# Kernel tuning notes

Measured on AMD Instinct MI355X. Metric: run time of the kernel, lower is better.

The kernel has to match this reference:

```python
import jax
import jax.numpy as jnp
from jax import lax
import numpy as np

D_MODEL = 1024
BATCH = 8
SEQ = 2048
DEPTH = 4
DEC_BATCH = 128
DEC_SEQ = 8

F32 = jnp.float32
N_MIXERS = 3
N_A = (DEPTH + 2) // N_MIXERS
N_B = (DEPTH + 1) // N_MIXERS
N_C = DEPTH // N_MIXERS
EXPAND = 2
BRANCH = EXPAND * D_MODEL
CONV_W = 4
EPS = 1e-6

LRU_WIDTH = BRANCH
LRU_BLOCKS = 8
LRU_BLOCK = LRU_WIDTH // LRU_BLOCKS
LRU_C = 8.0

SSD_HEAD_DIM = 64
SSD_HEADS = BRANCH // SSD_HEAD_DIM
SSD_STATE = 128
SSD_GROUPS = 8
SSD_CONV_DIM = BRANCH + 2 * SSD_GROUPS * SSD_STATE
SSD_CHUNK = 128

HGRN_KEY_DIM = 128
HGRN_HEADS = BRANCH // HGRN_KEY_DIM
HGRN_VAL_DIM = BRANCH // HGRN_HEADS
HGRN_CHUNK = 16

N_MEM = 256
X_HEADS = 4
X_HEAD_DIM = D_MODEL // X_HEADS


def rms_norm(x, g):
    xf = x.astype(F32)
    y = xf * lax.rsqrt(jnp.mean(xf * xf, axis=-1, keepdims=True) + EPS)
    return (y * g.astype(F32)).astype(x.dtype)


def causal_conv(u, state, w, b):
    L = u.shape[1]
    uu = jnp.concatenate([state.astype(u.dtype), u], axis=1)
    y = b + w[0] * uu[:, 0:L]
    for k in range(1, CONV_W):
        y = y + w[k] * uu[:, k:k + L]
    return y, uu[:, L:]


def linear_scan(a, b):
    def combine(left, right):
        a_l, b_l = left
        a_r, b_r = right
        return a_l * a_r, a_r * b_l + b_r
    _, h = lax.associative_scan(combine, (a, b), axis=1)
    return h


def pad_seq(t, pad):
    if pad == 0:
        return t
    widths = [(0, 0)] * t.ndim
    widths[1] = (0, pad)
    return jnp.pad(t, widths)


def rglru_mixer(x, conv_state, h0, w_in, conv_w, conv_b, w_a, b_a, w_x, b_x, lam, w_out):
    bsz, L, _ = x.shape
    u, gate = jnp.split(x @ w_in, 2, axis=-1)
    u, new_conv = causal_conv(u, conv_state, conv_w, conv_b)
    ub = u.reshape(bsz, L, LRU_BLOCKS, LRU_BLOCK)
    r = jax.nn.sigmoid((jnp.einsum('blhi,hij->blhj', ub, w_a).reshape(bsz, L, LRU_WIDTH) + b_a).astype(F32))
    i = jax.nn.sigmoid((jnp.einsum('blhi,hij->blhj', ub, w_x).reshape(bsz, L, LRU_WIDTH) + b_x).astype(F32))
    log_a = -LRU_C * r * jax.nn.softplus(-lam.astype(F32))
    a = jnp.exp(log_a)
    b = jnp.sqrt(-jnp.expm1(2.0 * log_a)) * (i * u.astype(F32))
    b = b.at[:, 0].add(a[:, 0] * h0.astype(F32))
    h = linear_scan(a, b)
    y = (h.astype(x.dtype) * jax.nn.silu(gate)) @ w_out
    return y, new_conv, h[:, -1].astype(x.dtype)


def ssd_chunked(xs, dt, a, bm, cm, s0):
    bsz, L, H, P = xs.shape
    G, N = SSD_GROUPS, SSD_STATE
    J = H // G
    Q = min(SSD_CHUNK, L)
    pad = (-L) % Q
    xs, dt, bm, cm = (pad_seq(t, pad) for t in (xs, dt, bm, cm))
    nc = (L + pad) // Q
    x = xs.reshape(bsz, nc, Q, G, J, P)
    dt = dt.reshape(bsz, nc, Q, G, J)
    bc = bm.reshape(bsz, nc, Q, G, N)
    cc = cm.reshape(bsz, nc, Q, G, N)
    acs = jnp.cumsum(dt * a.reshape(G, J), axis=2)
    xdt = x * dt[..., None]
    causal = jnp.tril(jnp.ones((Q, Q), dtype=bool))[:, :, None, None]
    seg = acs[:, :, :, None] - acs[:, :, None, :]
    decay = jnp.exp(jnp.where(causal, seg, -jnp.inf))
    cb = jnp.einsum('bclgn,bcsgn->bclsg', cc, bc)
    y_diag = jnp.einsum('bclsg,bclsgj,bcsgjp->bclgjp', cb, decay, xdt)
    decay_states = jnp.exp(acs[:, :, -1:] - acs)
    states = jnp.einsum('bclgn,bclgj,bclgjp->bcgjpn', bc, decay_states, xdt)
    chunk_decay = jnp.exp(acs[:, :, -1])

    def step(s, inp):
        st, dec = inp
        return s * dec[..., None, None] + st, s

    s_final, starts = lax.scan(step, s0.reshape(bsz, G, J, P, N),
                               (jnp.moveaxis(states, 1, 0), jnp.moveaxis(chunk_decay, 1, 0)))
    starts = jnp.moveaxis(starts, 0, 1)
    y_off = jnp.einsum('bclgn,bcgjpn,bclgj->bclgjp', cc, starts, jnp.exp(acs))
    y = (y_diag + y_off).reshape(bsz, nc * Q, H, P)[:, :L]
    return y, s_final.reshape(bsz, H, P, N)


def ssd_mixer(x, conv_state, s0, w_in, conv_w, conv_b, dt_bias, a_log, d_skip, norm_g, w_out):
    bsz, L, _ = x.shape
    proj = x @ w_in
    z = proj[..., :BRANCH]
    xbc = proj[..., BRANCH:BRANCH + SSD_CONV_DIM]
    dt_raw = proj[..., BRANCH + SSD_CONV_DIM:]
    xbc, new_conv = causal_conv(xbc, conv_state, conv_w, conv_b)
    xbc = jax.nn.silu(xbc).astype(F32)
    gn = SSD_GROUPS * SSD_STATE
    xs = xbc[..., :BRANCH].reshape(bsz, L, SSD_HEADS, SSD_HEAD_DIM)
    bm = xbc[..., BRANCH:BRANCH + gn].reshape(bsz, L, SSD_GROUPS, SSD_STATE)
    cm = xbc[..., BRANCH + gn:].reshape(bsz, L, SSD_GROUPS, SSD_STATE)
    dt = jax.nn.softplus(dt_raw.astype(F32) + dt_bias.astype(F32))
    a = -jnp.exp(a_log.astype(F32))
    y, s_new = ssd_chunked(xs, dt, a, bm, cm, s0.astype(F32))
    y = y + d_skip.astype(F32)[:, None] * xs
    y = y.reshape(bsz, L, BRANCH) * jax.nn.silu(z.astype(F32))
    yg = y.reshape(bsz, L, SSD_GROUPS, BRANCH // SSD_GROUPS)
    yg = yg * lax.rsqrt(jnp.mean(yg * yg, axis=-1, keepdims=True) + EPS)
    y = yg.reshape(bsz, L, BRANCH) * norm_g.astype(F32)
    return y.astype(x.dtype) @ w_out, new_conv, s_new.astype(x.dtype)


def gla_chunked(q, k, v, g, s0):
    bsz, L, H, _ = q.shape
    DV = v.shape[-1]
    Q = min(HGRN_CHUNK, L)
    pad = (-L) % Q
    nc = (L + pad) // Q

    def chunks(t):
        t = pad_seq(t, pad)
        return jnp.moveaxis(t.reshape(bsz, nc, Q, H, t.shape[-1]), 1, 0)

    causal = jnp.tril(jnp.ones((Q, Q), dtype=bool))

    def step(S, inp):
        qc, kc, vc, gc = inp
        G = jnp.cumsum(gc, axis=1)
        qg = qc * jnp.exp(G)
        att = jnp.einsum('blhd,bshd->bhls', qg, kc * jnp.exp(-G))
        att = jnp.where(causal, att, 0.0)
        o = jnp.einsum('bhls,bshv->blhv', att, vc) + jnp.einsum('blhd,bhdv->blhv', qg, S)
        g_last = G[:, -1]
        S = S * jnp.exp(g_last)[..., None] + jnp.einsum('bshd,bshv->bhdv', kc * jnp.exp(g_last[:, None] - G), vc)
        return S, o

    s_final, o = lax.scan(step, s0, (chunks(q), chunks(k), chunks(v), chunks(g)))
    o = jnp.moveaxis(o, 0, 1).reshape(bsz, nc * Q, H, DV)[:, :L]
    return o, s_final


def hgrn2_mixer(x, s0, lb, w_in, norm_g, w_out):
    bsz, L, _ = x.shape
    q, f, v, gate = jnp.split(x @ w_in, 4, axis=-1)
    shp = (bsz, L, HGRN_HEADS, HGRN_KEY_DIM)
    lb = lb.astype(F32)
    f = f.astype(F32)
    forget = lb + (1.0 - lb) * jax.nn.sigmoid(f)
    log_f = jnp.log(forget).reshape(shp)
    k = ((1.0 - lb) * jax.nn.sigmoid(-f)).reshape(shp)
    q = jax.nn.silu(q.astype(F32)).reshape(shp)
    v = v.astype(F32).reshape(bsz, L, HGRN_HEADS, HGRN_VAL_DIM)
    o, s_new = gla_chunked(q, k, v, log_f, s0.astype(F32))
    o = o * lax.rsqrt(jnp.mean(o * o, axis=-1, keepdims=True) + EPS)
    o = o.reshape(bsz, L, BRANCH) * norm_g.astype(F32) * jax.nn.silu(gate.astype(F32))
    return o.astype(x.dtype) @ w_out, s_new.astype(x.dtype)


def memory_kv(mem, g, w_k, w_v):
    m = rms_norm(mem, g)
    shp = mem.shape[:2] + (X_HEADS, X_HEAD_DIM)
    return (m @ w_k).reshape(shp), (m @ w_v).reshape(shp)


def memory_cross_attn(x, mem_k, mem_v, w_q, w_o):
    bsz, L, _ = x.shape
    q = (x @ w_q).reshape(bsz, L, X_HEADS, X_HEAD_DIM)
    s = jnp.einsum('blhd,bmhd->bhlm', q, mem_k.astype(q.dtype)).astype(F32) * (X_HEAD_DIM ** -0.5)
    p = jax.nn.softmax(s, axis=-1).astype(x.dtype)
    o = jnp.einsum('bhlm,bmhd->blhd', p, mem_v.astype(x.dtype)).reshape(bsz, L, D_MODEL)
    return o @ w_o


def run_trunk(x, mem_k, mem_v, rg_conv0, rg_h0, ssd_conv0, ssd_s0, hg_s0, P):
    cum = jnp.cumsum(jax.nn.softmax(P['hg_lower_bounds'].astype(F32), axis=0), axis=0)
    lower_bounds = cum - cum[0]
    rg_conv, rg_h, ssd_conv, ssd_s, hg_s = [], [], [], [], []
    for layer in range(DEPTH):
        kind, idx = layer % N_MIXERS, layer // N_MIXERS
        g = P['norm_g'][layer]
        h = rms_norm(x, g[0])
        if kind == 0:
            y, c_new, h_new = rglru_mixer(h, rg_conv0[idx], rg_h0[idx], P['rg_w_in'][idx], P['rg_conv_w'][idx],
                                          P['rg_conv_b'][idx], P['rg_w_a'][idx], P['rg_b_a'][idx], P['rg_w_x'][idx],
                                          P['rg_b_x'][idx], P['rg_lambda'][idx], P['rg_w_out'][idx])
            rg_conv.append(c_new)
            rg_h.append(h_new)
        elif kind == 1:
            y, c_new, s_new = ssd_mixer(h, ssd_conv0[idx], ssd_s0[idx], P['ssd_w_in'][idx], P['ssd_conv_w'][idx],
                                        P['ssd_conv_b'][idx], P['ssd_dt_bias'][idx], P['ssd_a_log'][idx],
                                        P['ssd_d'][idx], P['ssd_norm_g'][idx], P['ssd_w_out'][idx])
            ssd_conv.append(c_new)
            ssd_s.append(s_new)
        else:
            y, s_new = hgrn2_mixer(h, hg_s0[idx], lower_bounds[layer], P['hg_w_in'][idx], P['hg_norm_g'][idx],
                                   P['hg_w_out'][idx])
            hg_s.append(s_new)
        x = x + rms_norm(y, g[1])
        h = rms_norm(x, g[2])
        y = memory_cross_attn(h, mem_k[layer], mem_v[layer], P['x_w_q'][layer], P['x_w_o'][layer])
        x = x + rms_norm(y, g[3])
    return x, jnp.stack(rg_conv), jnp.stack(rg_h), jnp.stack(ssd_conv), jnp.stack(ssd_s), jnp.stack(hg_s)


def setup_inputs(seed: int = 0) -> dict:
# ... rest of the reference not shown
```

## Files before the change

kernel.hip:

```cpp
#include <hip/hip_runtime.h>
#include <cstdio>
#include <cstdint>

namespace pg8 {
#define PG8_LAS __attribute__((address_space(3)))
typedef unsigned short bf16_t;
typedef short bf16x8 __attribute__((ext_vector_type(8)));
typedef float f32x4 __attribute__((ext_vector_type(4)));
typedef unsigned u32x4 __attribute__((ext_vector_type(4)));
typedef unsigned u32x2 __attribute__((ext_vector_type(2)));
constexpr int BM = 256, BK = 64, HALF = 128, HTB = HALF * BK * 2, STAGE_BYTES = 8 * HTB, NXCD = 8, WGM = 8;

__host__ __device__ __forceinline__ int lds_byte(int r, int c) { const int st = (r >> 4) * 2 + (c >> 5), rr = r & 15, cc = c & 31, ob = rr * 64 + cc * 2; return st * 1024 + (ob ^ (((ob >> 9) & 1) << 5)); }
__host__ __device__ __forceinline__ void stage_rc(int b, int& R, int& C) { const int st = b / 1024, sb = b % 1024, swz = sb ^ (((sb >> 9) & 1) << 5); R = (st >> 1) * 16 + swz / 64; C = (st & 1) * 32 + (swz % 64) / 2; }
__host__ __device__ __forceinline__ int perm32(int rho) { const int n = rho >> 4, i = rho & 15; return 8 * (i >> 2) + 4 * n + (i & 3); }

struct Unit { int pm, pn; };
struct Gemm { const bf16_t* A; const bf16_t* Bt; int M, N, K, lda, a_shift; };

struct StaticOrder {
    int nM, nN, nwg, G, c;
    __host__ __device__ void init(int M, int N, int G_, int c_) { nM = M / BM; nN = N / BM; nwg = nM * nN; G = G_; c = c_; }
    __host__ __device__ bool next(int i, Unit& u) const {
        const long L = (long)i * G + c; if (L >= nwg) return false;
// ... 739 lines not shown
            for (int t = 0; t < tn; ++t) {
                const f32x4 fv = *(const LAS f32x4*)(Fs + t * 128 + 4 * dkq), kv = *(const LAS f32x4*)(Ks + t * 128 + 4 * dkq), qv = *(const LAS f32x4*)(Qs + t * 128 + 4 * dkq), vv = *(const LAS f32x4*)(Vs + t * 64 + 4 * dvq);
                const float ff[4] = {fv.x, fv.y, fv.z, fv.w}, kk[4] = {kv.x, kv.y, kv.z, kv.w}, qq[4] = {qv.x, qv.y, qv.z, qv.w};
                float acc[4] = {0.f, 0.f, 0.f, 0.f};
#pragma unroll
                for (int i = 0; i < 4; ++i) { S[i][0] = ff[i] * S[i][0] + kk[i] * vv.x; S[i][1] = ff[i] * S[i][1] + kk[i] * vv.y; S[i][2] = ff[i] * S[i][2] + kk[i] * vv.z; S[i][3] = ff[i] * S[i][3] + kk[i] * vv.w;
                    acc[0] += qq[i] * S[i][0]; acc[1] += qq[i] * S[i][1]; acc[2] += qq[i] * S[i][2]; acc[3] += qq[i] * S[i][3]; }
#pragma unroll
                for (int e = 0; e < 4; ++e) { acc[e] += __shfl_xor(acc[e], 16); acc[e] += __shfl_xor(acc[e], 32); }
                if (lane < 16) *(LAS f32x4*)(Pt + (t * 8 + wave) * 64 + 4 * dvq) = (f32x4){acc[0], acc[1], acc[2], acc[3]};
            }
            __syncthreads();
            { const int t = tid >> 4, d4 = (tid & 15) * 4;
              if (t < tn) { f32x4 s = (f32x4){0.f, 0.f, 0.f, 0.f};
#pragma unroll
                  for (int w = 0; w < 8; ++w) s = s + *(const LAS f32x4*)(Pt + (t * 8 + w) * 64 + d4);
                  *(GAS f32x4*)(OH + (size_t)(row0 + c0 + t) * BR + h * 128 + half * 64 + d4) = s; } }
            __syncthreads();
        }
#pragma unroll
        for (int i = 0; i < 4; ++i) *(GAS f32x4*)(sdst + (size_t)i * HG_DV) = (f32x4){S[i][0], S[i][1], S[i][2], S[i][3]};
    }
}
__device__ __forceinline__ void hgrn_norm(const Frame& F, const float* OH, const bf16* P, bf16* HG) {
    for (int r = F.gw; r < MT; r += F.NGW) {
        const GAS f32x4* orow = (const GAS f32x4*)(OH + (size_t)r * BR) + F.lane; GAS v2u* o8 = (GAS v2u*)(HG + (size_t)r * BR) + F.lane;
        const GAS v2u* g8 = (const GAS v2u*)(P + (size_t)r * 8192 + 6144) + F.lane;
#pragma unroll
        for (int j = 0; j < 8; ++j) { const f32x4 v = orow[64 * j]; float s = (v.x * v.x + v.y * v.y) + (v.z * v.z + v.w * v.w);
            s += __shfl_xor(s, 1); s += __shfl_xor(s, 2); s += __shfl_xor(s, 4); s += __shfl_xor(s, 8); s += __shfl_xor(s, 16);
            const float rstd = 1.0f / sqrtf(s * (1.f / 128.f) + EPS); const v2u gw = g8[64 * j];
            v2u w; w.x = pk2(v.x * rstd * silu_f(bflo(gw.x)), v.y * rstd * silu_f(bfhi(gw.x))); w.y = pk2(v.z * rstd * silu_f(bflo(gw.y)), v.w * rstd * silu_f(bfhi(gw.y))); o8[64 * j] = w; }
    }
}

struct RgF { const bf16* P; const bf16* Wax; const float* cw; const float* cb; const float* ba; const float* bx; const float* lam; const float* st_conv; const float* st_h;
             bf16* HG; float* rgc_p; float* rgc_s; float* rgh_p; float* rgh_s; };
constexpr int RGF_UP = 264, RGF_LGP = 132;
constexpr int RGF_LG = 64 * RGF_UP * 2, RGF_SEG = RGF_LG + 64 * RGF_LGP * 4, RGF_HC = RGF_SEG + 8 * 64 * 2 * 4;
__device__ __forceinline__ void rgf_load_raw(const RgF& p, int sample, int bt, int tile, int tq, size_t row0, int colb, v4u (&raw)[7]) {
#pragma unroll
    for (int m = 0; m < 7; ++m) {
        const int tl = tile * 64 + 4 * tq - 3 + m;
        if (sample && !(tq & 1) && m < 3) { const float* sp = p.st_conv + ((size_t)(bt * 8 + (tq >> 1)) * 3 + m) * BR + colb; const f32x4 s0 = *(const GAS f32x4*)sp, s1 = *(const GAS f32x4*)(sp + 4);
            raw[m].x = pk2(s0.x, s0.y); raw[m].y = pk2(s0.z, s0.w); raw[m].z = pk2(s1.x, s1.y); raw[m].w = pk2(s1.z, s1.w); }
        else if (tl >= 0) raw[m] = *(const GAS v4u*)(p.P + (row0 + tl) * 4096 + colb);
        else raw[m] = (v4u){0u, 0u, 0u, 0u};
    }
}
__device__ __forceinline__ void rg_fused(const Frame& F, const RgF& p, gu32* qctr) {
    LAS bf16* UC = (LAS bf16*)F.lds; LAS float* LG = (LAS float*)(F.lds + RGF_LG); LAS float* SEG = (LAS float*)(F.lds + RGF_SEG); LAS float* HC = (LAS float*)(F.lds + RGF_HC);
    const int tid = F.tid, lane = F.lane, wave = F.wave, l15 = lane & 15, lq = lane >> 4;
    const int tq = tid >> 5, v = tid & 31, c = tid & 63, sg = wave;
    int ui = blockIdx.x;
    for (;;) {
        int sample, bt, slice;
        if (ui < BP * 32) { sample = 0; bt = ui >> 5; slice = ui & 31; ui += F.G; }
        else { const int su = q_next(qctr, (volatile LAS unsigned*)(F.lds + MISC_OFF + 64), tid); if (su >= 16 * 32) break; sample = 1; bt = su >> 5; slice = su & 31; }
        const int j = slice >> 2, sq = slice & 3, chan = slice * 64 + c, colb = 256 * j + 8 * v;
        const int ntile = sample ? 1 : LP / 64; const size_t row0 = sample ? (size_t)MP + (size_t)bt * 64 : (size_t)bt * LP;
        float cw0[8], cw1[8], cw2[8], cw3[8], cbs[8];
#pragma unroll
        for (int e = 0; e < 8; ++e) { cw0[e] = p.cw[0 * BR + colb + e]; cw1[e] = p.cw[1 * BR + colb + e]; cw2[e] = p.cw[2 * BR + colb + e]; cw3[e] = p.cw[3 * BR + colb + e]; cbs[e] = p.cb[colb + e]; }
        bf16x8 Wf[8];
        { const bf16* wr = p.Wax + (size_t)(512 * j + (wave >> 2) * 256 + sq * 64 + 16 * (wave & 3) + l15) * 256 + 8 * lq;
#pragma unroll
          for (int ks = 0; ks < 8; ++ks) Wf[ks] = *(const GAS bf16x8*)(wr + ks * 32); }
        const float sp = softplus_f(-p.lam[chan]), ba = p.ba[chan], bx = p.bx[chan];
        v4u raw[7];
        rgf_load_raw(p, sample, bt, 0, tq, row0, colb, raw);
        __syncthreads();
        if (tid < 64) HC[tid] = 0.f;
        for (int tile = 0; tile < ntile; ++tile) {
            float u[7][8];
#pragma unroll
            for (int m = 0; m < 7; ++m) unpack8(raw[m], u[m]);
#pragma unroll
            for (int i = 0; i < 4; ++i) { float o[8];
#pragma unroll
                for (int e = 0; e < 8; ++e) o[e] = cbs[e] + cw0[e] * u[i][e] + cw1[e] * u[i + 1][e] + cw2[e] * u[i + 2][e] + cw3[e] * u[i + 3][e];
                *(LAS v4u*)(UC + (4 * tq + i) * RGF_UP + 8 * v) = pack8(o); }
            if ((v >> 3) == sq && (sample ? (tq & 1) : (tile == ntile - 1 && tq == 15))) {
                float* dst = sample ? p.rgc_s + ((size_t)(bt * 8 + (tq >> 1)) * 3) * BR + colb : p.rgc_p + ((size_t)bt * 3) * BR + colb;
#pragma unroll
                for (int i = 1; i < 4; ++i) { *(GAS f32x4*)(dst + (size_t)(i - 1) * BR) = (f32x4){u[i + 3][0], u[i + 3][1], u[i + 3][2], u[i + 3][3]}; *(GAS f32x4*)(dst + (size_t)(i - 1) * BR + 4) = (f32x4){u[i + 3][4], u[i + 3][5], u[i + 3][6], u[i + 3][7]}; } }
            __syncthreads();
            if (tile + 1 < ntile) rgf_load_raw(p, sample, bt, tile + 1, tq, row0, colb, raw);
            const size_t rseg = row0 + tile * 64 + 8 * sg;
            unsigned short gt[8];
#pragma unroll
            for (int tt = 0; tt < 8; ++tt) gt[tt] = *(const GAS bf16*)(p.P + (rseg + tt) * 4096 + 2048 + chan);
#pragma unroll
            for (int rb = 0; rb < 4; ++rb) { f32x4 acc = (f32x4){0.f, 0.f, 0.f, 0.f};
#pragma unroll
                for (int ks = 0; ks < 8; ++ks) acc = MFMA32(*(const LAS bf16x8*)(UC + (16 * rb + l15) * RGF_UP + ks * 32 + 8 * lq), Wf[ks], acc);
                LAS float* lg = LG + (16 * rb + 4 * lq) * RGF_LGP + 16 * wave + l15; lg[0] = acc.x; lg[RGF_LGP] = acc.y; lg[2 * RGF_LGP] = acc.z; lg[3 * RGF_LGP] = acc.w; }
            __syncthreads();
            float a_[8], b_[8]; float As = 1.f, Hs = 0.f;
#pragma unroll
            for (int tt = 0; tt < 8; ++tt) { const int t = 8 * sg + tt; const float la = LG[t * RGF_LGP + c] + ba, lx = LG[t * RGF_LGP + 64 + c] + bx; const float uu = bf2f(UC[t * RGF_UP + sq * 64 + c]);
                const float rr = sigmoid_f(la), ii = sigmoid_f(lx); const float a = __expf(-8.0f * rr * sp); const float bb = sqrtf(fmaxf(1.0f - a * a, 0.f)) * (ii * uu);
                a_[tt] = a; b_[tt] = bb; As *= a; Hs = a * Hs + bb; }
            SEG[(sg * 64 + c) * 2] = As; SEG[(sg * 64 + c) * 2 + 1] = Hs;
            __syncthreads();
            float h;
            if (sample) h = p.st_h[(size_t)(bt * 8 + sg) * BR + chan];
            else { h = HC[(tile & 1) * 64 + c];
                for (int jj = 0; jj < sg; ++jj) h = SEG[(jj * 64 + c) * 2] * h + SEG[(jj * 64 + c) * 2 + 1]; }
#pragma unroll
            for (int tt = 0; tt < 8; ++tt) { h = a_[tt] * h + b_[tt]; *(GAS bf16*)(p.HG + (rseg + tt) * BR + chan) = (bf16)f2bf(h * silu_f(bf2f(gt[tt]))); }
            if (sample) p.rgh_s[(size_t)(bt * 8 + sg) * BR + chan] = h;
            else if (sg == 7) { HC[((tile + 1) & 1) * 64 + c] = h; if (tile == ntile - 1) p.rgh_p[(size_t)bt * BR + chan] = h; }
        }
    }
}

__device__ __forceinline__ void attn_prompt(const Frame& F, const bf16* Q, const bf16* KP, const bf16* VT, bf16* O) {
    const int lane = F.lane, l15 = lane & 15, lq = lane >> 4;
    for (int ui = blockIdx.x; ui < BP * 4 * 16; ui += F.G) {
        const int qt = ui & 15, h = (ui >> 4) & 3, b = ui >> 6;
        const int r0 = b * LP + qt * 128 + F.wave * 16;
        bf16x8 Qb[8];
#pragma unroll
        for (int ks = 0; ks < 8; ++ks) Qb[ks] = *(const GAS bf16x8*)(Q + (size_t)(r0 + l15) * DM + h * 256 + ks * 32 + 8 * lq);
        f32x4 ST[16];
        const bf16* kb_base = KP + (size_t)(b * NMEM + l15) * DM + h * 256 + 8 * lq;
#pragma unroll
        for (int kb = 0; kb < 16; ++kb) { f32x4 acc = (f32x4){0.f, 0.f, 0.f, 0.f};
#pragma unroll
            for (int ks = 0; ks < 8; ++ks) { const bf16x8 Ka = *(const GAS bf16x8*)(kb_base + (size_t)(kb * 16) * DM + ks * 32); acc = __builtin_amdgcn_mfma_f32_16x16x32_bf16(Ka, Qb[ks], acc, 0, 0, 0); }
            ST[kb] = acc; }
        float mx = -3.0e38f;
#pragma unroll
        for (int kb = 0; kb < 16; ++kb) mx = fmaxf(mx, fmaxf(fmaxf(ST[kb].x, ST[kb].y), fmaxf(ST[kb].z, ST[kb].w)));
        mx = fmaxf(mx, __shfl_xor(mx, 16)); mx = fmaxf(mx, __shfl_xor(mx, 32));
        float sum = 0.f;
#pragma unroll
        for (int kb = 0; kb < 16; ++kb) { ST[kb].x = __expf(ST[kb].x - mx); ST[kb].y = __expf(ST[kb].y - mx); ST[kb].z = __expf(ST[kb].z - mx); ST[kb].w = __expf(ST[kb].w - mx); sum += (ST[kb].x + ST[kb].y) + (ST[kb].z + ST[kb].w); }
        sum += __shfl_xor(sum, 16); sum += __shfl_xor(sum, 32);
        const float inv = 1.0f / sum;
        bf16x8 Pb[8];
#pragma unroll
        for (int s = 0; s < 8; ++s) { v4u w; w.x = pk2(ST[2 * s].x, ST[2 * s].y); w.y = pk2(ST[2 * s].z, ST[2 * s].w); w.z = pk2(ST[2 * s + 1].x, ST[2 * s + 1].y); w.w = pk2(ST[2 * s + 1].z, ST[2 * s + 1].w); Pb[s] = __builtin_bit_cast(bf16x8, w); }
        const bf16* vt_base = VT + (size_t)(h * 256 + l15) * 2048 + b * NMEM + 4 * lq;
#pragma unroll 4
        for (int db = 0; db < 16; ++db) { f32x4 acc = (f32x4){0.f, 0.f, 0.f, 0.f};
#pragma unroll
            for (int s = 0; s < 8; ++s) { const bf16* vp = vt_base + (size_t)(db * 16) * 2048 + 32 * s; const v2u lo = *(const GAS v2u*)vp, hi = *(const GAS v2u*)(vp + 16);
                v4u w; w.x = lo.x; w.y = lo.y; w.z = hi.x; w.w = hi.y; acc = __builtin_amdgcn_mfma_f32_16x16x32_bf16(__builtin_bit_cast(bf16x8, w), Pb[s], acc, 0, 0, 0); }
            v2u w; w.x = pk2(acc.x * inv, acc.y * inv); w.y = pk2(acc.z * inv, acc.w * inv);
            *(GAS v2u*)(O + (size_t)(r0 + l15) * DM + h * 256 + db * 16 + 4 * lq) = w; }
    }
}
__device__ __forceinline__ void attn_sample(const Frame& F, const bf16* Q, const float* CK, const float* CV, bf16* O) {
    LAS float* redm = (LAS float*)F.lds;
    LAS float* reds = redm + 64;
    LAS float* Pl = reds + 64;
    LAS float* Ored = Pl + 8 * 256;
    const int lane = F.lane, l15 = lane & 15, lq = lane >> 4, wave = F.wave, tid = F.tid;
    for (int ui = blockIdx.x; ui < BS * 4; ui += F.G) {
        const int h = ui & 3, b = ui >> 2;
        bf16x8 Qb[8];
#pragma unroll
        for (int ks = 0; ks < 8; ++ks) { v4u w = (v4u){0u, 0u, 0u, 0u}; if (l15 < 8) w = *(const GAS v4u*)(Q + (size_t)(MP + b * LS + l15) * DM + h * 256 + ks * 32 + 8 * lq); Qb[ks] = __builtin_bit_cast(bf16x8, w); }
        f32x4 ST[2];
#pragma unroll
        for (int kb = 0; kb < 2; ++kb) { f32x4 acc = (f32x4){0.f, 0.f, 0.f, 0.f};
            const float* kp = CK + ((size_t)(b * NMEM + wave * 32 + kb * 16 + l15)) * DM + h * 256 + 8 * lq;
#pragma unroll
            for (int ks = 0; ks < 8; ++ks) { const f32x4 k0 = *(const GAS f32x4*)(kp + ks * 32), k1 = *(const GAS f32x4*)(kp + ks * 32 + 4);
                v4u w; w.x = pk2(k0.x, k0.y); w.y = pk2(k0.z, k0.w); w.z = pk2(k1.x, k1.y); w.w = pk2(k1.z, k1.w);
                acc = __builtin_amdgcn_mfma_f32_16x16x32_bf16(__builtin_bit_cast(bf16x8, w), Qb[ks], acc, 0, 0, 0); }
            ST[kb] = acc; }
        float mx = fmaxf(fmaxf(fmaxf(ST[0].x, ST[0].y), fmaxf(ST[0].z, ST[0].w)), fmaxf(fmaxf(ST[1].x, ST[1].y), fmaxf(ST[1].z, ST[1].w)));
        mx = fmaxf(mx, __shfl_xor(mx, 16)); mx = fmaxf(mx, __shfl_xor(mx, 32));
        if (lane < 8) redm[wave * 8 + lane] = mx;
        __syncthreads();
        float gm = -3.0e38f;
#pragma unroll
        for (int w = 0; w < 8; ++w) gm = fmaxf(gm, redm[w * 8 + (l15 & 7)]);
        float sum = 0.f;
#pragma unroll
        for (int kb = 0; kb < 2; ++kb) { ST[kb].x = __expf(ST[kb].x - gm); ST[kb].y = __expf(ST[kb].y - gm); ST[kb].z = __expf(ST[kb].z - gm); ST[kb].w = __expf(ST[kb].w - gm); sum += (ST[kb].x + ST[kb].y) + (ST[kb].z + ST[kb].w);
            if (l15 < 8) *(LAS f32x4*)(Pl + l15 * 256 + wave * 32 + kb * 16 + 4 * lq) = ST[kb]; }
        sum += __shfl_xor(sum, 16); sum += __shfl_xor(sum, 32);
        if (lane < 8) reds[wave * 8 + lane] = sum;
        __syncthreads();
        f32x4 o[8];
#pragma unroll
        for (int q = 0; q < 8; ++q) o[q] = (f32x4){0.f, 0.f, 0.f, 0.f};
        const float* vp = CV + ((size_t)(b * NMEM + wave * 32)) * DM + h * 256 + 4 * lane;
#pragma unroll 4
        for (int k = 0; k < 32; ++k) { const f32x4 v = *(const GAS f32x4*)(vp + (size_t)k * DM);
#pragma unroll
            for (int q = 0; q < 8; ++q) { const float pq = Pl[q * 256 + wave * 32 + k]; o[q] = o[q] + v * pq; } }
#pragma unroll
        for (int q = 0; q < 8; ++q) *(LAS f32x4*)(Ored + (wave * 8 + q) * 256 + 4 * lane) = o[q];
        __syncthreads();
        { const int q = tid >> 6, d4 = (tid & 63) * 4; float tot = 0.f;
#pragma unroll
          for (int w = 0; w < 8; ++w) tot += reds[w * 8 + q];
          f32x4 s = (f32x4){0.f, 0.f, 0.f, 0.f};
#pragma unroll
          for (int w = 0; w < 8; ++w) s = s + *(const LAS f32x4*)(Ored + (w * 8 + q) * 256 + d4);
          const float inv = 1.0f / tot; v2u w2; w2.x = pk2(s.x * inv, s.y * inv); w2.y = pk2(s.z * inv, s.w * inv);
          *(GAS v2u*)(O + (size_t)(MP + b * LS + q) * DM + h * 256 + d4) = w2; }
        __syncthreads();
    }
}

constexpr int REP_GEMM = 1, REP_SCAN = 1, REP_ATT = 1, REP_MISC = 1, REP_PRO = 1;
__device__ __forceinline__ int opq(int v) { asm volatile("" : "+s"(v)); return v; }
typedef const __attribute__((address_space(4))) Args* ArgsP;
__device__ __forceinline__ Frame make_frame(LAS unsigned char* lds) {
    Frame F; int t = threadIdx.x; asm volatile("" : "+v"(t));
    F.lds = lds; F.tid = t; F.lane = t & 63; F.wave = __builtin_amdgcn_readfirstlane(t >> 6);
    F.G = gridDim.x; { const int bx = blockIdx.x; F.vcu = (F.G % 8 == 0) ? (bx % 8) * (F.G / 8) + bx / 8 : bx; }
    F.gw = F.vcu * NWAVES + F.wave; F.NGW = F.G * NWAVES; F.gt = F.vcu * NTHR + F.tid; F.NGT = F.G * NTHR;
    return F;
}
#define PH_BEGIN ArgsP A_ = ap0; asm volatile("" : "+s"(A_)); const Frame F = make_frame(ldsp); unsigned char* const ws = A_->ws; float* const OUT = A_->out; (void)OUT; (void)ws

__global__ void __launch_bounds__(NTHR, 2) mega_fwd(Args args) {
    extern __shared__ __attribute__((aligned(16))) unsigned char lds[];
    LAS unsigned char* const ldsp = (LAS unsigned char*)lds;
    const ArgsP ap0 = (ArgsP)__builtin_amdgcn_kernarg_segment_ptr();
    XcdBarrier bar;
    { volatile LAS unsigned* MISC = (volatile LAS unsigned*)(ldsp + MISC_OFF);
      for (int u = threadIdx.x; u < (LDS_BYTES - LDSCTL_OFF) / 4; u += NTHR) ((LAS unsigned*)(ldsp + LDSCTL_OFF))[u] = 0u;
      __syncthreads();
      bar = xcd_barrier_post((unsigned*)(args.ws + WS_CTL) + 4096, MISC + 8); }
#define GRID_BAR() xcd_barrier(bar)

    for (int rep = 0, nrep_ = opq(REP_PRO); rep < nrep_; ++rep) { PH_BEGIN; p0_prologue(F, A_); }
    GRID_BAR();

    for (int rep = 0, nrep_ = opq(REP_GEMM); rep < nrep_; ++rep) { PH_BEGIN; pg8::Gemm g{(const bf16*)(ws + WS_MEMN), (const bf16*)(ws + WS_WMEM), BP * NMEM, 8192, DM, DM, -1}; pg8::StaticOrder S; S.init(g.M, g.N, F.G, (int)blockIdx.x);
      pg8::EpiMemKV E{OUT + O_MKP, OUT + O_MVP, (bf16*)(ws + WS_KP)};
      pg8::gemm_phase<pg8::EpiMemKV, pg8::StaticOrder>(F.lds, g, S, E); }
    for (int rep = 0, nrep_ = opq(REP_GEMM); rep < nrep_; ++rep) { PH_BEGIN; pg8::Gemm g{(const bf16*)(ws + WS_WMEM) + (size_t)4096 * DM, (const bf16*)(ws + WS_MEMN), 4096, BP * NMEM, DM, DM, -1}; pg8::StaticOrder S; S.init(g.M, g.N, F.G, (int)blockIdx.x);
      pg8::EpiBf16 E{(bf16*)(ws + WS_VT), BP * NMEM};
      pg8::gemm_phase<pg8::EpiBf16, pg8::StaticOrder>(F.lds, g, S, E); }

    for (int layer = 0; layer < DEPTH; ++layer) {
        const int kind = layer % 3, idx = layer / 3;
        for (int rep = 0, nrep_ = opq(REP_GEMM); rep < nrep_; ++rep) { PH_BEGIN;
          const bf16* win = kind == 0 ? (const bf16*)(ws + WS_RGWIN) + (size_t)idx * 4096 * DM : kind == 1 ? (const bf16*)(ws + WS_SSDWIN) : (const bf16*)(ws + WS_HGWIN);
          const int nin = kind == 0 ? 4096 : kind == 1 ? SSD_NPAD : 8192;
          pg8::Gemm g{(const bf16*)(ws + WS_XN), win, MT, nin, DM, DM, -1}; pg8::StaticOrder S; S.init(MT, nin, F.G, (int)blockIdx.x);
          pg8::EpiBf16 E{(bf16*)(ws + WS_P), nin};
          pg8::gemm_phase<pg8::EpiBf16, pg8::StaticOrder>(F.lds, g, S, E); }
        GRID_BAR();
        if (kind == 0) {
            for (int rep = 0, nrep_ = opq(REP_SCAN); rep < nrep_; ++rep) { PH_BEGIN;
              RgF rp{(const bf16*)(ws + WS_P), (const bf16*)(ws + WS_RGWAX) + (size_t)idx * 4096 * 256, A_->in[I_RG_CW] + (size_t)idx * 4 * BR, A_->in[I_RG_CB] + (size_t)idx * BR,
                     A_->in[I_RG_BA] + (size_t)idx * BR, A_->in[I_RG_BX] + (size_t)idx * BR, A_->in[I_RG_LAM] + (size_t)idx * BR,
                     A_->in[I_ST_RGC] + (size_t)idx * BS * 3 * BR, A_->in[I_ST_RGH] + (size_t)idx * BS * BR, (bf16*)(ws + WS_HGB),
                     OUT + O_RGCP + (size_t)idx * BP * 3 * BR, OUT + O_RGCS + (size_t)idx * BS * 3 * BR, OUT + O_RGHP + (size_t)idx * BP * BR, OUT + O_RGHS + (size_t)idx * BS * BR};
              rg_fused(F, rp, (gu32*)(ws + WS_CTL) + 8192 + 64 * (2 + idx) + 256 * rep); }
        } else if (kind == 1) {
            for (int rep = 0, nrep_ = opq(REP_MISC); rep < nrep_; ++rep) { PH_BEGIN;
              conv_phase<true>(F, (const bf16*)(ws + WS_P), SSD_NPAD, 2048, SSD_CONV, A_->in[I_ST_SC], A_->in[I_SSD_CW], A_->in[I_SSD_CB], (bf16*)(ws + WS_T1), OUT + O_SCP, OUT + O_SCS);
              ssd_dt_phase(F, (const bf16*)(ws + WS_P), A_->in[I_SSD_DTB], (float*)(ws + WS_DT)); }
            GRID_BAR();
            for (int rep = 0, nrep_ = opq(REP_SCAN); rep < nrep_; ++rep) { PH_BEGIN; ssd_prompt(F, (const bf16*)(ws + WS_T1), (const float*)(ws + WS_DT), A_->in[I_SSD_ALOG], (float*)(ws + WS_T2), (float*)(ws + WS_T3), OUT + O_SSP);
              ssd_scan(F, (const bf16*)(ws + WS_T1), (const float*)(ws + WS_DT), A_->in[I_SSD_ALOG], A_->in[I_ST_SS], (float*)(ws + WS_T2), OUT + O_SSS, (gu32*)(ws + WS_CTL) + 8192 + 64 * 1); }
            GRID_BAR();
            for (int rep = 0, nrep_ = opq(REP_MISC); rep < nrep_; ++rep) { PH_BEGIN; ssd_norm(F, (const float*)(ws + WS_T2), (const float*)(ws + WS_T3), (const bf16*)(ws + WS_T1), (const bf16*)(ws + WS_P), A_->in[I_SSD_D], (bf16*)(ws + WS_HGB)); }
        } else {
            for (int rep = 0, nrep_ = opq(REP_SCAN); rep < nrep_; ++rep) { PH_BEGIN; hgrn_prompt(F, (const bf16*)(ws + WS_P), (const float*)(ws + WS_LB) + (size_t)layer * BR, (float*)(ws + WS_T2), OUT + O_HSP);
              hgrn_scan(F, (const bf16*)(ws + WS_P), (const float*)(ws + WS_LB) + (size_t)layer * BR, A_->in[I_ST_HG], (float*)(ws + WS_T2), OUT + O_HSS, (gu32*)(ws + WS_CTL) + 8192 + 64 * 0); }
            GRID_BAR();
            for (int rep = 0, nrep_ = opq(REP_MISC); rep < nrep_; ++rep) { PH_BEGIN; hgrn_norm(F, (const float*)(ws + WS_T2), (const bf16*)(ws + WS_P), (bf16*)(ws + WS_HGB)); }
        }
        GRID_BAR();
        for (int rep = 0, nrep_ = opq(REP_GEMM); rep < nrep_; ++rep) { PH_BEGIN;
          const bf16* wout = kind == 0 ? (const bf16*)(ws + WS_RGWOUT) + (size_t)idx * DM * BR : kind == 1 ? (const bf16*)(ws + WS_SSDWOUT) : (const bf16*)(ws + WS_HGWOUT);
          pg8::Gemm g{(const bf16*)(ws + WS_HGB), wout, MT, DM, BR, BR, -1}; pg8::StaticOrder S; S.init(MT, DM, F.G, (int)blockIdx.x);
          pg8::EpiF32 E{(float*)(ws + WS_Y), DM};
          pg8::gemm_phase<pg8::EpiF32, pg8::StaticOrder>(F.lds, g, S, E); }
        GRID_BAR();
        { PH_BEGIN; thin_pass(F, (const float*)(ws + WS_Y), OUT, (bf16*)(ws + WS_XN), A_->in[I_NG] + (size_t)(layer * 4 + 1) * DM, true); }
        GRID_BAR();
        for (int rep = 0, nrep_ = opq(REP_GEMM); rep < nrep_; ++rep) { PH_BEGIN; pg8::Gemm g{(const bf16*)(ws + WS_XN), (const bf16*)(ws + WS_XWQ) + (size_t)layer * DM * DM, MT, DM, DM, DM, -1}; pg8::StaticOrder S; S.init(MT, DM, F.G, (int)blockIdx.x);
          pg8::EpiBf16 E{(bf16*)(ws + WS_Q), DM};
          pg8::gemm_phase<pg8::EpiBf16, pg8::StaticOrder>(F.lds, g, S, E); }
        GRID_BAR();
        for (int rep = 0, nrep_ = opq(REP_ATT); rep < nrep_; ++rep) { PH_BEGIN; attn_prompt(F, (const bf16*)(ws + WS_Q), (const bf16*)(ws + WS_KP) + (size_t)layer * 2048 * DM, (const bf16*)(ws + WS_VT) + (size_t)layer * 1024 * 2048, (bf16*)(ws + WS_OA)); }
        for (int rep = 0, nrep_ = opq(REP_ATT); rep < nrep_; ++rep) { PH_BEGIN; attn_sample(F, (const bf16*)(ws + WS_Q), A_->in[I_CK] + (size_t)layer * BS * NMEM * DM, A_->in[I_CV] + (size_t)layer * BS * NMEM * DM, (bf16*)(ws + WS_OA)); }
        GRID_BAR();
        for (int rep = 0, nrep_ = opq(REP_GEMM); rep < nrep_; ++rep) { PH_BEGIN; pg8::Gemm g{(const bf16*)(ws + WS_OA), (const bf16*)(ws + WS_XWO) + (size_t)layer * DM * DM, MT, DM, DM, DM, -1}; pg8::StaticOrder S; S.init(MT, DM, F.G, (int)blockIdx.x);
          pg8::EpiF32 E{(float*)(ws + WS_Y), DM};
          pg8::gemm_phase<pg8::EpiF32, pg8::StaticOrder>(F.lds, g, S, E); }
        GRID_BAR();
        { PH_BEGIN; thin_pass(F, (const float*)(ws + WS_Y), OUT, (bf16*)(ws + WS_XN), A_->in[I_NG] + (size_t)(layer * 4 + 3) * DM, layer + 1 < DEPTH); }
        if (layer + 1 < DEPTH) GRID_BAR();
    }
}

extern "C" void kernel_launch(void* const* d_in, const int* in_sizes, int n_in, void* d_out, int out_size, void* d_ws, size_t ws_size, hipStream_t stream) {
    static int grid = 0;
    if (grid == 0) {
        if (n_in != N_IN || (size_t)out_size != O_END || ws_size < WS_END) { fprintf(stderr, "kernel_launch: unexpected sizes: n_in %d out %d ws %zu\n", n_in, out_size, ws_size); grid = -1; return; }
        int dev = 0, cus = 0, per_cu = 0;
        if (hipGetDevice(&dev) != hipSuccess || hipDeviceGetAttribute(&cus, hipDeviceAttributeMultiprocessorCount, dev) != hipSuccess) { grid = -1; return; }
        if (hipFuncSetAttribute((const void*)mega_fwd, hipFuncAttributeMaxDynamicSharedMemorySize, LDS_BYTES) != hipSuccess) { fprintf(stderr, "kernel_launch: hipFuncSetAttribute failed\n"); grid = -1; return; }
        if (hipOccupancyMaxActiveBlocksPerMultiprocessor(&per_cu, (const void*)mega_fwd, NTHR, LDS_BYTES) != hipSuccess || per_cu < 1) fprintf(stderr, "kernel_launch: occupancy query reports %d\n", per_cu);
        (void)hipGetLastError();
        grid = cus;
    }
    if (grid < 0) return;
    (void)hipMemsetAsync((char*)d_ws + WS_CTL, 0, CTL_ZERO_BYTES, stream);
    Args a{};
    for (int i = 0; i < N_IN; ++i) a.in[i] = (const float*)d_in[i];
    a.out = (float*)d_out; a.ws = (unsigned char*)d_ws;
    unsigned char* ws = (unsigned char*)d_ws;
    int nd = 0, items = 0;
    auto add = [&](const float* src, const float* gain, size_t dst_off, int K, int N, float scale) {
        WDesc& d = a.wd[nd++]; d.src = src; d.gain = gain; d.dst = (bf16*)(ws + dst_off); d.K = K; d.N = N; d.scale = scale; d.item0 = items; items += (K / 64) * (N / 32); };
    const float* NG = a.in[I_NG];
    for (int l = 0; l < DEPTH; ++l) {
        add(a.in[I_XWK] + (size_t)l * DM * DM, a.in[I_MNG] + (size_t)l * DM, WS_WMEM + ((size_t)l * 1024) * DM * 2, DM, DM, 1.f);
        add(a.in[I_XWV] + (size_t)l * DM * DM, a.in[I_MNG] + (size_t)l * DM, WS_WMEM + ((size_t)4096 + (size_t)l * 1024) * DM * 2, DM, DM, 1.f);
    }
    for (int i = 0; i < 2; ++i) {
        const int layer = 3 * i;
        add(a.in[I_RG_WIN] + (size_t)i * DM * 4096, NG + (size_t)(layer * 4 + 0) * DM, WS_RGWIN + (size_t)i * 4096 * DM * 2, DM, 4096, 1.f);
        for (int j = 0; j < 8; ++j) {
            add(a.in[I_RG_WA] + ((size_t)i * 8 + j) * 256 * 256, nullptr, WS_RGWAX + ((size_t)i * 4096 + (size_t)j * 512) * 256 * 2, 256, 256, 1.f);
            add(a.in[I_RG_WX] + ((size_t)i * 8 + j) * 256 * 256, nullptr, WS_RGWAX + ((size_t)i * 4096 + (size_t)j * 512 + 256) * 256 * 2, 256, 256, 1.f);
        }
        add(a.in[I_RG_WOUT] + (size_t)i * BR * DM, nullptr, WS_RGWOUT + (size_t)i * DM * BR * 2, BR, DM, 1.f);
    }
    add(a.in[I_SSD_WIN], NG + (size_t)(1 * 4 + 0) * DM, WS_SSDWIN, DM, SSD_NIN, 1.f);
    add(a.in[I_SSD_WOUT], a.in[I_SSD_NG], WS_SSDWOUT, BR, DM, 1.f);
    add(a.in[I_HG_WIN], NG + (size_t)(2 * 4 + 0) * DM, WS_HGWIN, DM, 8192, 1.f);
    add(a.in[I_HG_WOUT], a.in[I_HG_NG], WS_HGWOUT, BR, DM, 1.f);
    for (int l = 0; l < DEPTH; ++l) {
        add(a.in[I_XWQ] + (size_t)l * DM * DM, NG + (size_t)(l * 4 + 2) * DM, WS_XWQ + (size_t)l * DM * DM * 2, DM, DM, 0.0625f);
        add(a.in[I_XWO] + (size_t)l * DM * DM, nullptr, WS_XWO + (size_t)l * DM * DM * 2, DM, DM, 1.f);
    }
    if (nd != NWD) { fprintf(stderr, "kernel_launch: descriptor count %d != %d\n", nd, NWD); return; }
    a.nitems = items; a.pad = 0;
    hipLaunchKernelGGL(mega_fwd, dim3(grid), dim3(NTHR), LDS_BYTES, stream, a);
    const hipError_t le = hipPeekAtLastError();
    if (le != hipSuccess) fprintf(stderr, "kernel_launch: launch failed: %s\n", hipGetErrorName(le));
}
```

Measured before the change: 5.071 ms.

## Stage prompt cross-attention K and V tiles in LDS and process two query tiles per wave

Result: faster. 4.457 ms (-12.1%).

```diff
diff --git a/kernel.hip b/kernel.hip
--- a/kernel.hip
+++ b/kernel.hip
@@ -915,6 +915,72 @@
             *(GAS v2u*)(O + (size_t)(r0 + l15) * DM + h * 256 + db * 16 + 4 * lq) = w; }
     }
 }
+constexpr int ATP = 264;
+static_assert(256 * ATP * 2 <= LDSCTL_OFF, "attention LDS");
+__device__ __forceinline__ void attn_prompt2(const Frame& F, const bf16* Q, const bf16* KP, const bf16* VT, bf16* O) {
+    LAS bf16* T = (LAS bf16*)F.lds;
+    const int lane = F.lane, l15 = lane & 15, lq = lane >> 4, tid = F.tid;
+    for (int ui = blockIdx.x; ui < BP * 4 * 8; ui += F.G) {
+        const int qt = ui & 7, h = (ui >> 3) & 3, b = ui >> 5;
+        const int r0 = b * LP + qt * 256 + F.wave * 32;
+        __syncthreads();
+        { const bf16* src = KP + (size_t)(b * NMEM) * DM + h * 256;
+#pragma unroll 4
+          for (int i = 0; i < 16; ++i) { const int item = tid + 512 * i, key = item >> 5, v = item & 31; *(LAS v4u*)(T + key * ATP + 8 * v) = *(const GAS v4u*)(src + (size_t)key * DM + 8 * v); } }
+        __syncthreads();
+        bf16x8 Pb[2][2][4]; float mxh[2][2], smh[2][2];
+        {
+            bf16x8 Qb[2][8];
+#pragma unroll
+            for (int qs = 0; qs < 2; ++qs)
+#pragma unroll
+                for (int ks = 0; ks < 8; ++ks) Qb[qs][ks] = *(const GAS bf16x8*)(Q + (size_t)(r0 + 16 * qs + l15) * DM + h * 256 + ks * 32 + 8 * lq);
+#pragma unroll
+            for (int hf = 0; hf < 2; ++hf) {
+                f32x4 ST[2][8];
+#pragma unroll
+                for (int kb = 0; kb < 8; ++kb) { f32x4 a0 = (f32x4){0.f, 0.f, 0.f, 0.f}, a1 = (f32x4){0.f, 0.f, 0.f, 0.f};
+#pragma unroll
+                    for (int ks = 0; ks < 8; ++ks) { const bf16x8 Ka = *(const LAS bf16x8*)(T + ((hf * 8 + kb) * 16 + l15) * ATP + ks * 32 + 8 * lq); a0 = MFMA32(Ka, Qb[0][ks], a0); a1 = MFMA32(Ka, Qb[1][ks], a1); }
+                    ST[0][kb] = a0; ST[1][kb] = a1; }
+#pragma unroll
+                for (int qs = 0; qs < 2; ++qs) {
+                    float mx = -3.0e38f;
+#pragma unroll
+                    for (int kb = 0; kb < 8; ++kb) mx = fmaxf(mx, fmaxf(fmaxf(ST[qs][kb].x, ST[qs][kb].y), fmaxf(ST[qs][kb].z, ST[qs][kb].w)));
+                    mx = fmaxf(mx, __shfl_xor(mx, 16)); mx = fmaxf(mx, __shfl_xor(mx, 32));
+                    float sum = 0.f;
+#pragma unroll
+                    for (int kb = 0; kb < 8; ++kb) { f32x4 e; e.x = __expf(ST[qs][kb].x - mx); e.y = __expf(ST[qs][kb].y - mx); e.z = __expf(ST[qs][kb].z - mx); e.w = __expf(ST[qs][kb].w - mx); ST[qs][kb] = e; sum += (e.x + e.y) + (e.z + e.w); }
+                    sum += __shfl_xor(sum, 16); sum += __shfl_xor(sum, 32);
+                    mxh[hf][qs] = mx; smh[hf][qs] = sum;
+#pragma unroll
+                    for (int sI = 0; sI < 4; ++sI) { v4u w; w.x = pg8::cvt_pk_bf16(ST[qs][2 * sI].x, ST[qs][2 * sI].y); w.y = pg8::cvt_pk_bf16(ST[qs][2 * sI].z, ST[qs][2 * sI].w); w.z = pg8::cvt_pk_bf16(ST[qs][2 * sI + 1].x, ST[qs][2 * sI + 1].y); w.w = pg8::cvt_pk_bf16(ST[qs][2 * sI + 1].z, ST[qs][2 * sI + 1].w); Pb[hf][qs][sI] = __builtin_bit_cast(bf16x8, w); }
+                }
+            }
+        }
+        float c0[2], c1[2];
+#pragma unroll
+        for (int qs = 0; qs < 2; ++qs) { const float m = fmaxf(mxh[0][qs], mxh[1][qs]); const float e0 = __expf(mxh[0][qs] - m), e1 = __expf(mxh[1][qs] - m); const float inv = 1.0f / (e0 * smh[0][qs] + e1 * smh[1][qs]); c0[qs] = e0 * inv; c1[qs] = e1 * inv; }
+        __syncthreads();
+        { const bf16* src = VT + (size_t)(h * 256) * 2048 + b * NMEM;
+#pragma unroll 4
+          for (int i = 0; i < 16; ++i) { const int item = tid + 512 * i, d = item >> 5, v = item & 31; *(LAS v4u*)(T + d * ATP + 8 * v) = *(const GAS v4u*)(src + (size_t)d * 2048 + 8 * v); } }
+        __syncthreads();
+#pragma unroll 2
+        for (int db = 0; db < 16; ++db) { f32x4 a00 = (f32x4){0.f, 0.f, 0.f, 0.f}, a01 = a00, a10 = a00, a11 = a00;
+#pragma unroll
+            for (int sI = 0; sI < 4; ++sI) {
+                { const LAS bf16* vp = T + (db * 16 + l15) * ATP + 32 * sI + 4 * lq; const v2u lo = *(const LAS v2u*)vp, hi = *(const LAS v2u*)(vp + 16);
+                  v4u w; w.x = lo.x; w.y = lo.y; w.z = hi.x; w.w = hi.y; const bf16x8 Va = __builtin_bit_cast(bf16x8, w); a00 = MFMA32(Va, Pb[0][0][sI], a00); a01 = MFMA32(Va, Pb[0][1][sI], a01); }
+                { const LAS bf16* vp = T + (db * 16 + l15) * ATP + 128 + 32 * sI + 4 * lq; const v2u lo = *(const LAS v2u*)vp, hi = *(const LAS v2u*)(vp + 16);
+                  v4u w; w.x = lo.x; w.y = lo.y; w.z = hi.x; w.w = hi.y; const bf16x8 Va = __builtin_bit_cast(bf16x8, w); a10 = MFMA32(Va, Pb[1][0][sI], a10); a11 = MFMA32(Va, Pb[1][1][sI], a11); } }
+            const f32x4 o0 = a00 * c0[0] + a10 * c1[0], o1 = a01 * c0[1] + a11 * c1[1];
+            v2u w0, w1; w0.x = pk2(o0.x, o0.y); w0.y = pk2(o0.z, o0.w); w1.x = pk2(o1.x, o1.y); w1.y = pk2(o1.z, o1.w);
+            *(GAS v2u*)(O + (size_t)(r0 + l15) * DM + h * 256 + db * 16 + 4 * lq) = w0; *(GAS v2u*)(O + (size_t)(r0 + 16 + l15) * DM + h * 256 + db * 16 + 4 * lq) = w1; }
+    }
+    __syncthreads();
+}
 __device__ __forceinline__ void attn_sample(const Frame& F, const bf16* Q, const float* CK, const float* CV, bf16* O) {
     LAS float* redm = (LAS float*)F.lds;
     LAS float* reds = redm + 64;
@@ -1049,7 +1115,7 @@
           pg8::EpiBf16 E{(bf16*)(ws + WS_Q), DM};
           pg8::gemm_phase<pg8::EpiBf16, pg8::StaticOrder>(F.lds, g, S, E); }
         GRID_BAR();
-        for (int rep = 0, nrep_ = opq(REP_ATT); rep < nrep_; ++rep) { PH_BEGIN; attn_prompt(F, (const bf16*)(ws + WS_Q), (const bf16*)(ws + WS_KP) + (size_t)layer * 2048 * DM, (const bf16*)(ws + WS_VT) + (size_t)layer * 1024 * 2048, (bf16*)(ws + WS_OA)); }
+        for (int rep = 0, nrep_ = opq(REP_ATT); rep < nrep_; ++rep) { PH_BEGIN; attn_prompt2(F, (const bf16*)(ws + WS_Q), (const bf16*)(ws + WS_KP) + (size_t)layer * 2048 * DM, (const bf16*)(ws + WS_VT) + (size_t)layer * 1024 * 2048, (bf16*)(ws + WS_OA)); }
         for (int rep = 0, nrep_ = opq(REP_ATT); rep < nrep_; ++rep) { PH_BEGIN; attn_sample(F, (const bf16*)(ws + WS_Q), A_->in[I_CK] + (size_t)layer * BS * NMEM * DM, A_->in[I_CV] + (size_t)layer * BS * NMEM * DM, (bf16*)(ws + WS_OA)); }
         GRID_BAR();
         for (int rep = 0, nrep_ = opq(REP_GEMM); rep < nrep_; ++rep) { PH_BEGIN; pg8::Gemm g{(const bf16*)(ws + WS_OA), (const bf16*)(ws + WS_XWO) + (size_t)layer * DM * DM, MT, DM, DM, DM, -1}; pg8::StaticOrder S; S.init(MT, DM, F.G, (int)blockIdx.x);
```
